# Optimization experiments

Hardware: AMD Instinct MI355X
Metric: run time of the kernel (lower is better)

Reference implementation:

```python
"""Hybrid streaming-encoder trunk: DEPTH layers of parallel head-group token mixing plus a squared-ReLU MLP.

Each layer (pre-RMSNorm, plain residual adds):
  h = x + W_out( GroupRMSNorm( concat[ A(n), B(n), C(n) ] ) ),   n = RMSNorm(x)
  y = h + W_down( relu(W_up RMSNorm(h))^2 )
where one combined input projection of n is split column-wise into
  A: chunked attention (8 heads x 64) over own chunk + 8 previous chunks of 64 frames,
     learned per-head bias indexed by clipped relative distance
  B: short gated convolution (256 ch): Bg * causal_depthwise_conv3(Cg * xh)
  C: gMLP spatial gating (256 ch, 4 groups): u * (tril(W_s) LN(v) + b) in blocks of 128 positions
A final RMSNorm is applied after the last layer.

Inputs:  x (BATCH, SEQ, D_MODEL) float32 plus per-layer parameters stacked on a leading DEPTH axis.
Output:  (BATCH, SEQ, D_MODEL).
"""
import jax, jax.numpy as jnp
from jax import lax
import numpy as np

D_MODEL = 1024
BATCH = 2
SEQ = 16384
DEPTH = 4

CHUNK = 64
LEFT_CHUNKS = 8
BAND = (LEFT_CHUNKS + 1) * CHUNK
ATT_HEAD_DIM = 64
ATT_HEADS = D_MODEL // 128
ATT_WIDTH = ATT_HEADS * ATT_HEAD_DIM
REL_CLIP = 128
CONV_CH = D_MODEL // 4
CONV_K = 3
SG_WIDTH = D_MODEL // 4
SG_GROUPS = 4
SG_GROUP_DIM = SG_WIDTH // SG_GROUPS
SG_BLOCK = 128
GROUP_DIM = 64
MIX_WIDTH = ATT_WIDTH + CONV_CH + SG_WIDTH
N_GROUPS = MIX_WIDTH // GROUP_DIM
IN_WIDTH = 3 * ATT_WIDTH + 3 * CONV_CH + 2 * SG_WIDTH
D_FF = 4 * D_MODEL
EPS = 1e-6


def rms_norm(x, g):
    xf = x.astype(jnp.float32)
    y = xf * lax.rsqrt(jnp.mean(xf * xf, axis=-1, keepdims=True) + EPS)
    return (y * g.astype(jnp.float32)).astype(x.dtype)


def layer_norm(x, g, b):
    xf = x.astype(jnp.float32)
    mu = jnp.mean(xf, axis=-1, keepdims=True)
    var = jnp.mean(jnp.square(xf - mu), axis=-1, keepdims=True)
    y = (xf - mu) * lax.rsqrt(var + EPS)
    return (y * g.astype(jnp.float32) + b.astype(jnp.float32)).astype(x.dtype)


def chunked_rel_attention(q, k, v, rel_bias):
    b, s, h, dh = q.shape
    n_c = s // CHUNK
    qc = q.reshape(b, n_c, CHUNK, h, dh)
    pad = ((0, 0), (LEFT_CHUNKS, 0), (0, 0), (0, 0), (0, 0))
    kp = jnp.pad(k.reshape(b, n_c, CHUNK, h, dh), pad)
    vp = jnp.pad(v.reshape(b, n_c, CHUNK, h, dh), pad)
    kb = jnp.stack([kp[:, j:j + n_c] for j in range(LEFT_CHUNKS + 1)], axis=2).reshape(b, n_c, BAND, h, dh)
    vb = jnp.stack([vp[:, j:j + n_c] for j in range(LEFT_CHUNKS + 1)], axis=2).reshape(b, n_c, BAND, h, dh)
    rel = jnp.arange(CHUNK)[:, None] + LEFT_CHUNKS * CHUNK - jnp.arange(BAND)[None, :]
    idx = jnp.clip(rel, -REL_CLIP, REL_CLIP) + REL_CLIP
    bias = rel_bias.astype(jnp.float32)[:, idx]
    key_chunk = jnp.arange(n_c)[:, None] - LEFT_CHUNKS + jnp.arange(BAND)[None, :] // CHUNK
    valid = key_chunk >= 0
    scores = jnp.einsum('bnqhd,bnkhd->bnhqk', qc, kb).astype(jnp.float32) * (dh ** -0.5)
    scores = scores + bias[None, None]
    scores = jnp.where(valid[None, :, None, None, :], scores, jnp.float32(-1e30))
    p = jax.nn.softmax(scores, axis=-1).astype(v.dtype)
    out = jnp.einsum('bnhqk,bnkhd->bnqhd', p, vb)
    return out.reshape(b, s, h * dh)


def gated_short_conv(bg, cg, xh, conv_w):
    z = cg * xh
    s = z.shape[1]
    zp = jnp.pad(z, ((0, 0), (CONV_K - 1, 0), (0, 0)))
    y = sum(zp[:, j:j + s] * conv_w[j] for j in range(CONV_K))
    return bg * y


def spatial_gating(u, v, ln_g, ln_b, sg_w, sg_b):
    b, s, _ = u.shape
    u = jax.nn.gelu(u, approximate=False)
    v = layer_norm(jax.nn.gelu(v, approximate=False), ln_g, ln_b)
    vb = v.reshape(b, s // SG_BLOCK, SG_BLOCK, SG_GROUPS, SG_GROUP_DIM)
    mask = jnp.tril(jnp.ones((SG_BLOCK, SG_BLOCK), dtype=sg_w.dtype))
    ws = sg_w * mask[None]
    mixed = jnp.einsum('gts,bnsgc->bntgc', ws, vb) + sg_b.T[None, None, :, :, None]
    return u * mixed.reshape(b, s, SG_WIDTH)


def setup_inputs(seed: int = 0) -> dict:
    key = jax.random.key(seed)
    ks = jax.random.split(key, 16)
    f32 = jnp.float32
    nrm = lambda k, shp, sc: jax.random.normal(k, shp, f32) * sc
    return {
        "x": nrm(ks[0], (BATCH, SEQ, D_MODEL), 1.0),
        "mix_norm_g": 1.0 + nrm(ks[1], (DEPTH, D_MODEL), 0.02),
        "w_in": nrm(ks[2], (DEPTH, D_MODEL, IN_WIDTH), D_MODEL ** -0.5),
        "rel_bias": nrm(ks[3], (DEPTH, ATT_HEADS, 2 * REL_CLIP + 1), 0.1),
        "conv_w": nrm(ks[4], (DEPTH, CONV_K, CONV_CH), CONV_K ** -0.5),
        "sg_ln_g": 1.0 + nrm(ks[5], (DEPTH, SG_WIDTH), 0.02),
        "sg_ln_b": nrm(ks[6], (DEPTH, SG_WIDTH), 0.02),
        "sg_w": nrm(ks[7], (DEPTH, SG_GROUPS, SG_BLOCK, SG_BLOCK), 0.5 * SG_BLOCK ** -0.5),
        "sg_b": 1.0 + nrm(ks[8], (DEPTH, SG_GROUPS, SG_BLOCK), 0.02),
        "group_norm_g": 1.0 + nrm(ks[9], (DEPTH, MIX_WIDTH), 0.02),
        "w_out": nrm(ks[10], (DEPTH, MIX_WIDTH, D_MODEL), 0.5 * MIX_WIDTH ** -0.5),
        "mlp_norm_g": 1.0 + nrm(ks[11], (DEPTH, D_MODEL), 0.02),
        "w_up": nrm(ks[12], (DEPTH, D_MODEL, D_FF), D_MODEL ** -0.5),
        "w_down": nrm(ks[13], (DEPTH, D_FF, D_MODEL), 0.5 * D_FF ** -0.5),
        "final_norm_g": 1.0 + nrm(ks[14], (D_MODEL,), 0.02),
    }


def reference(x, mix_norm_g, w_in, rel_bias, conv_w, sg_ln_g, sg_ln_b, sg_w, sg_b,
              group_norm_g, w_out, mlp_norm_g, w_up, w_down, final_norm_g):
    b, s, _ = x.shape
    cuts = np.cumsum([ATT_WIDTH, ATT_WIDTH, ATT_WIDTH, CONV_CH, CONV_CH, CONV_CH, SG_WIDTH])
    for l in range(DEPTH):
        n = rms_norm(x, mix_norm_g[l])
        proj = jnp.einsum('bsd,de->bse', n, w_in[l])
        q, k, v, bg, cg, xh, su, sv = jnp.split(proj, cuts, axis=-1)
        shp = (b, s, ATT_HEADS, ATT_HEAD_DIM)
        y_a = chunked_rel_attention(q.reshape(shp), k.reshape(shp), v.reshape(shp), rel_bias[l])
        y_b = gated_short_conv(bg, cg, xh, conv_w[l])
        y_c = spatial_gating(su, sv, sg_ln_g[l], sg_ln_b[l], sg_w[l], sg_b[l])
        mixed = jnp.concatenate([y_a, y_b, y_c], axis=-1)
        g = group_norm_g[l].reshape(N_GROUPS, GROUP_DIM)
        mixed = rms_norm(mixed.reshape(b, s, N_GROUPS, GROUP_DIM), g).reshape(b, s, MIX_WIDTH)
        x = x + jnp.einsum('bse,ed->bsd', mixed, w_out[l])
        hdn = jnp.einsum('bsd,df->bsf', rms_norm(x, mlp_norm_g[l]), w_up[l])
        hdn = jnp.square(jax.nn.relu(hdn))
        x = x + jnp.einsum('bsf,fd->bsd', hdn, w_down[l])
    return rms_norm(x, final_norm_g)
```

## Files before the change

### kernel.hip

```cpp
#include <hip/hip_runtime.h>
#include <hip/hip_cooperative_groups.h>
#include <cstdio>
#include <cstdint>
namespace cg = cooperative_groups;
namespace pg8 {
#define PG8_LAS __attribute__((address_space(3)))
typedef unsigned short bf16_t;
typedef short bf16x8 __attribute__((ext_vector_type(8)));
typedef float f32x4 __attribute__((ext_vector_type(4)));
typedef unsigned u32x4 __attribute__((ext_vector_type(4)));
constexpr int BM = 256, BK = 64, HALF = 128, HTB = HALF * BK * 2  , STAGE_BYTES = 8 * HTB, NXCD = 8, WGM = 8;

__host__ __device__ __forceinline__ int lds_byte(int r, int c) { const int st = (r >> 4) * 2 + (c >> 5), rr = r & 15, cc = c & 31, ob = rr * 64 + cc * 2; return st * 1024 + (ob ^ (((ob >> 9) & 1) << 5)); }
__host__ __device__ __forceinline__ void stage_rc(int b, int& R, int& C) { const int st = b / 1024, sb = b % 1024, swz = sb ^ (((sb >> 9) & 1) << 5); R = (st >> 1) * 16 + swz / 64; C = (st & 1) * 32 + (swz % 64) / 2; }
__host__ __device__ __forceinline__ int perm32(int rho) { const int n = rho >> 4, i = rho & 15; return 8 * (i >> 2) + 4 * n + (i & 3); }

struct Unit { int pm, pn; };
struct Gemm { const bf16_t* A; const bf16_t* Bt; int M, N, K; };

struct StaticOrder {
    int nM, nN, nwg, G, c;
    __host__ __device__ void init(int M, int N, int G_, int c_) { nM = M / BM; nN = N / BM; nwg = nM * nN; G = G_; c = c_; }
    __host__ __device__ bool next(int i, Unit& u) const {
        const long L = (long)i * G + c; if (L >= nwg) return false;
// ... 41 lines not shown
        const float sc = (MODE == 0 && u.pn < 2) ? qscale : 1.0f; const bool act = (MODE == 0 && u.pn >= 9);
#pragma unroll
        for (int ai = 0; ai < 2; ++ai)
#pragma unroll
            for (int m = 0; m < 4; ++m) { const int ro = ai * HALF + m * 16; const float rs = row_rstd(sbase + soff + ro * 64) * sc; char* rowp = obase + ooff + (size_t)ro * LDC * 2;
#pragma unroll
                for (int bj = 0; bj < 2; ++bj) { f32x4 v0 = acc[ai][bj][m][0] * rs, v1 = acc[ai][bj][m][1] * rs;
                    if (MODE == 0) { if (act) { f32x2 a = gelu_pk((f32x2){v0[0], v0[1]}), b = gelu_pk((f32x2){v0[2], v0[3]}), c = gelu_pk((f32x2){v1[0], v1[1]}), d = gelu_pk((f32x2){v1[2], v1[3]});
                        v0 = (f32x4){a.x, a.y, b.x, b.y}; v1 = (f32x4){c.x, c.y, d.x, d.y}; } }
                    else { v0 = __builtin_elementwise_max(v0, (f32x4){0.f, 0.f, 0.f, 0.f}); v1 = __builtin_elementwise_max(v1, (f32x4){0.f, 0.f, 0.f, 0.f}); v0 = v0 * v0; v1 = v1 * v1; }
                    u32x4 w; w.x = cvtpk(v0[0], v0[1]); w.y = cvtpk(v0[2], v0[3]); w.z = cvtpk(v1[0], v1[1]); w.w = cvtpk(v1[2], v1[3]);
                    *(u32x4*)(rowp + bj * HALF * 2) = w; } }
    }
};
struct EpiRes {
    static constexpr bool PERM = false, AFTER_DRAIN = false;
    bf16_t* xb; float* ss;
    __device__ __forceinline__ void operator()(const f32x4 (&acc)[2][2][4][2], const Unit& u, int wr, int wc, int fr, int fq) const {
        const int rl = wr * 64 + fr;
        unsigned eoff = (unsigned)(rl * 1024 + wc * 32 + 4 * fq) * 2u, soff = (unsigned)(rl * 16 + wc) * 4u;
        asm volatile("" : "+v"(eoff), "+v"(soff));
        char* xbase = (char*)(xb + (size_t)u.pm * BM * 1024 + (size_t)u.pn * BM);
        char* sbase = (char*)ss + (size_t)u.pm * BM * 64 + u.pn * 16;
#pragma unroll
        for (int ai = 0; ai < 2; ++ai)
#pragma unroll
            for (int m = 0; m < 4; ++m) { const int ro = ai * HALF + m * 16; float q = 0.f; u32x2 b[2][2];
#pragma unroll
                for (int bj = 0; bj < 2; ++bj)
#pragma unroll
                    for (int n = 0; n < 2; ++n) b[bj][n] = *(const u32x2*)(xbase + eoff + (ro * 1024 + bj * HALF + n * 16) * 2);
#pragma unroll
                for (int bj = 0; bj < 2; ++bj)
#pragma unroll
                    for (int n = 0; n < 2; ++n) { const u32x2 bw = b[bj][n];
                        const f32x4 bb = (f32x4){__uint_as_float(bw.x << 16), __uint_as_float(bw.x & 0xffff0000u), __uint_as_float(bw.y << 16), __uint_as_float(bw.y & 0xffff0000u)};
                        const f32x4 o = bb + acc[ai][bj][m][n];
                        u32x2 w; w.x = cvtpk(o[0], o[1]); w.y = cvtpk(o[2], o[3]); *(u32x2*)(xbase + eoff + (ro * 1024 + bj * HALF + n * 16) * 2) = w;
                        q += (o[0] * o[0] + o[1] * o[1]) + (o[2] * o[2] + o[3] * o[3]); }
                q += __shfl_xor(q, 16); q += __shfl_xor(q, 32);
                if (fq == 0) *(float*)(sbase + soff + ro * 64) = q; }
    }
};
template <class Epi, class Sched, bool ALIGN_EPI = false, bool SP2 = false>
__device__ __forceinline__ void gemm_phase(PG8_LAS unsigned char* lds, const Gemm g, const Sched& S, const Epi& E) {
    int tid_ = threadIdx.x; asm volatile("" : "+v"(tid_));
    const int tid = tid_, wid = __builtin_amdgcn_readfirstlane(tid >> 6), lane = tid & 63, wr = wid >> 2, wc = wid & 3, fr = lane & 15, fq = lane >> 4;
    const int K = g.K, nt = K / BK;
    unsigned voffA[2], voffB[2];
#pragma unroll
    for (int i = 0; i < 2; ++i) { int R, C; stage_rc(tid * 16 + i * 8192, R, C); const int Rb = Epi::PERM ? ((R & ~31) + perm32(R & 31)) : R;
        voffA[i] = (unsigned)(R * K + C) * 2u; voffB[i] = (unsigned)(Rb * K + C) * 2u; }
    const size_t kstep = (size_t)(BK * 2);
    const size_t hstep = (size_t)HALF * K * 2;
    const size_t tstep = 2 * hstep;
    const unsigned ldsw = (unsigned)wid * 1024u;
    const int aoff = lds_byte(wr * 64 + fr, fq * 8), boff = lds_byte(wc * 32 + fr, fq * 8);
#define PG8_SA(b, h) (((b) * 2 + (h)) * HTB)
#define PG8_SB(b, h) ((4 + (b) * 2 + (h)) * HTB)
#define PG8_STAGE(bufoff, gbase, voff) do { _Pragma("unroll") for (int _i = 0; _i < 2; ++_i) \
        __builtin_amdgcn_global_load_lds((const unsigned*)((const char*)(gbase) + (voff)[_i]), (PG8_LAS unsigned*)(lds + (bufoff) + ldsw + _i * 8192), 16, 0, 0); } while (0)
#define PG8_LDA(dst, b, h) do { _Pragma("unroll") for (int m = 0; m < 4; ++m) _Pragma("unroll") for (int k = 0; k < 2; ++k) dst[m][k] = *(const PG8_LAS bf16x8*)(lds + PG8_SA(b, h) + aoff + m * 2048 + k * 1024); } while (0)
#define PG8_LDB(dst, b, h) do { _Pragma("unroll") for (int n = 0; n < 2; ++n) _Pragma("unroll") for (int k = 0; k < 2; ++k) dst[n][k] = *(const PG8_LAS bf16x8*)(lds + PG8_SB(b, h) + boff + n * 2048 + k * 1024); } while (0)
#define PG8_MMA(ai, bj, At, Bt) do { __builtin_amdgcn_s_setprio(1); _Pragma("unroll") for (int m = 0; m < 4; ++m) _Pragma("unroll") for (int n = 0; n < 2; ++n) _Pragma("unroll") for (int k = 0; k < 2; ++k) \
        acc[ai][bj][m][n] = __builtin_amdgcn_mfma_f32_16x16x32_bf16(Bt[n][k], At[m][k], acc[ai][bj][m][n], 0, 0, 0); __builtin_amdgcn_s_setprio(0); } while (0)
#define PG8_WAIT_V(n) asm volatile("s_waitcnt vmcnt(" #n ")" ::: "memory")
#define PG8_WAIT_L(n) asm volatile("s_waitcnt lgkmcnt(" #n ")" ::: "memory")
#define PG8_BAR __builtin_amdgcn_s_barrier()
#define PG8_SCHED __builtin_amdgcn_sched_barrier(0)
    Unit cur, nxt; int ui = 0;
    if (!S.next(0, cur)) return;
    f32x4 acc[2][2][4][2];
#pragma unroll
    for (int a = 0; a < 2; ++a)
#pragma unroll
        for (int b = 0; b < 2; ++b)
#pragma unroll
            for (int m = 0; m < 4; ++m)
#pragma unroll
                for (int n = 0; n < 2; ++n) acc[a][b][m][n] = (f32x4){0.f, 0.f, 0.f, 0.f};
    bf16x8 At[4][2], B0[2][2], B1[2][2];
    const char* cA = (const char*)g.A + (size_t)cur.pm * tstep; const char* cB = (const char*)g.Bt + (size_t)cur.pn * tstep;
    S.a_ready(cur);
    if constexpr (SP2) {
        PG8_STAGE(PG8_SB(0, 0), cB, voffB); PG8_STAGE(PG8_SB(0, 1), cB + hstep, voffB); PG8_STAGE(PG8_SA(0, 0), cA, voffA); PG8_STAGE(PG8_SA(0, 1), cA + hstep, voffA);
        if (wr == 1) PG8_BAR;
        PG8_WAIT_V(2); PG8_BAR;
        PG8_STAGE(PG8_SB(1, 0), cB + kstep, voffB); PG8_STAGE(PG8_SA(1, 0), cA + kstep, voffA); PG8_STAGE(PG8_SB(1, 1), cB + hstep + kstep, voffB);
        PG8_WAIT_V(6); PG8_BAR;
    } else {
        PG8_STAGE(PG8_SB(0, 0), cB, voffB); PG8_STAGE(PG8_SA(0, 0), cA, voffA); PG8_STAGE(PG8_SB(0, 1), cB + hstep, voffB); PG8_STAGE(PG8_SA(0, 1), cA + hstep, voffA);
        if (wr == 1) PG8_BAR;
        PG8_WAIT_V(4); PG8_BAR;
        PG8_STAGE(PG8_SB(1, 0), cB + kstep, voffB); PG8_STAGE(PG8_SA(1, 0), cA + kstep, voffA); PG8_STAGE(PG8_SB(1, 1), cB + hstep + kstep, voffB);
        PG8_WAIT_V(6); PG8_BAR;
    }
    for (;;) {
        const bool has_next = S.next(ui + 1, nxt);
        const char* nA = has_next ? (const char*)g.A + (size_t)nxt.pm * tstep : cA; const char* nB = has_next ? (const char*)g.Bt + (size_t)nxt.pn * tstep : cB;
        for (int t = 0; t < nt; t += 2) {
            const bool last = (t == nt - 2);
            const char* a1 = cA + (size_t)(t + 1) * kstep;
            const char* a2 = last ? nA : cA + (size_t)(t + 2) * kstep; const char* b2 = last ? nB : cB + (size_t)(t + 2) * kstep;
            const char* a3 = a2 + kstep; const char* b3 = b2 + kstep;
            if (last && has_next) S.a_ready(nxt);
            if constexpr (SP2) {
            PG8_LDB(B0, 0, 0); PG8_LDB(B1, 0, 1); PG8_SCHED; PG8_LDA(At, 0, 0); PG8_STAGE(PG8_SA(1, 1), a1 + hstep, voffA);
            PG8_WAIT_V(8); PG8_WAIT_L(0); PG8_BAR; PG8_MMA(0, 0, At, B0); PG8_MMA(0, 1, At, B1); PG8_BAR; PG8_SCHED;
            PG8_LDA(At, 0, 1); PG8_STAGE(PG8_SB(0, 0), b2, voffB); PG8_STAGE(PG8_SB(0, 1), b2 + hstep, voffB); PG8_STAGE(PG8_SA(0, 0), a2, voffA);
            PG8_WAIT_V(8); PG8_WAIT_L(0); PG8_BAR; PG8_MMA(1, 0, At, B0); PG8_MMA(1, 1, At, B1); PG8_BAR; PG8_SCHED;
            PG8_LDB(B0, 1, 0); PG8_LDB(B1, 1, 1); PG8_SCHED; PG8_LDA(At, 1, 0); PG8_STAGE(PG8_SA(0, 1), a2 + hstep, voffA);
            PG8_WAIT_V(8); PG8_WAIT_L(0); PG8_BAR; PG8_MMA(0, 0, At, B0); PG8_MMA(0, 1, At, B1); PG8_BAR; PG8_SCHED;
            PG8_LDA(At, 1, 1); PG8_STAGE(PG8_SB(1, 0), b3, voffB); PG8_STAGE(PG8_SB(1, 1), b3 + hstep, voffB); PG8_STAGE(PG8_SA(1, 0), a3, voffA);
            PG8_WAIT_V(8); PG8_WAIT_L(0); PG8_BAR; PG8_MMA(1, 0, At, B0); PG8_MMA(1, 1, At, B1); PG8_BAR; PG8_SCHED;
            } else {
            PG8_LDB(B0, 0, 0); PG8_SCHED; PG8_LDA(At, 0, 0); PG8_STAGE(PG8_SA(1, 1), a1 + hstep, voffA);
            PG8_WAIT_L(8); PG8_BAR; PG8_WAIT_L(0); PG8_MMA(0, 0, At, B0); PG8_BAR; PG8_SCHED;
            PG8_LDB(B1, 0, 1); PG8_STAGE(PG8_SB(0, 0), b2, voffB);
            PG8_BAR; PG8_WAIT_L(0); PG8_MMA(0, 1, At, B1); PG8_BAR;
            PG8_LDA(At, 0, 1); PG8_STAGE(PG8_SA(0, 0), a2, voffA);
            PG8_BAR; PG8_WAIT_L(0); PG8_MMA(1, 0, At, B0); PG8_BAR; PG8_SCHED;
            PG8_STAGE(PG8_SB(0, 1), b2 + hstep, voffB);
            PG8_WAIT_V(6); PG8_BAR; PG8_MMA(1, 1, At, B1); PG8_BAR;
            PG8_LDB(B0, 1, 0); PG8_SCHED; PG8_LDA(At, 1, 0); PG8_STAGE(PG8_SA(0, 1), a2 + hstep, voffA);
            PG8_WAIT_L(8); PG8_BAR; PG8_WAIT_L(0); PG8_MMA(0, 0, At, B0); PG8_BAR; PG8_SCHED;
            PG8_LDB(B1, 1, 1); PG8_STAGE(PG8_SB(1, 0), b3, voffB);
            PG8_BAR; PG8_WAIT_L(0); PG8_MMA(0, 1, At, B1); PG8_BAR;
            PG8_LDA(At, 1, 1); PG8_STAGE(PG8_SA(1, 0), a3, voffA);
            PG8_BAR; PG8_WAIT_L(0); PG8_MMA(1, 0, At, B0); PG8_BAR; PG8_SCHED;
            PG8_STAGE(PG8_SB(1, 1), b3 + hstep, voffB);
            PG8_WAIT_V(6); PG8_BAR; PG8_MMA(1, 1, At, B1); PG8_BAR;
            }
        }
        if constexpr (ALIGN_EPI) { if (wr == 0) PG8_BAR; }
        if constexpr (!Epi::AFTER_DRAIN) { E(acc, cur, wr, wc, fr, fq); S.done(cur); }
        if (!has_next) break;
#pragma unroll
        for (int a = 0; a < 2; ++a)
#pragma unroll
            for (int b = 0; b < 2; ++b)
#pragma unroll
                for (int m = 0; m < 4; ++m)
#pragma unroll
                    for (int n = 0; n < 2; ++n) acc[a][b][m][n] = (f32x4){0.f, 0.f, 0.f, 0.f};
        cur = nxt; cA = nA; cB = nB; ++ui;
        if constexpr (ALIGN_EPI) { if (wr == 1) PG8_BAR; }
    }
    PG8_WAIT_V(0);
    if constexpr (!ALIGN_EPI) { if (wr == 0) PG8_BAR; }
    PG8_BAR;
    if constexpr (Epi::AFTER_DRAIN) { E.fused(acc, cur, wr, wc, fr, fq, lds, wid, lane); S.done(cur); }
#undef PG8_SA
#undef PG8_SB
#undef PG8_STAGE
#undef PG8_LDA
#undef PG8_LDB
#undef PG8_MMA
#undef PG8_WAIT_V
#undef PG8_WAIT_L
#undef PG8_BAR
#undef PG8_SCHED
}
}

constexpr int BATCH = 2, SEQ = 16384, DM = 1024, DEPTH = 4, M_TOK = BATCH * SEQ;
constexpr int PW = 2816;
constexpr int COL_K = 512, COL_V = 1024, COL_BG = 1536, COL_CG = 1792, COL_XH = 2048, COL_SU = 2304, COL_SV = 2560;
constexpr int DFF = 4096, NCHUNK = SEQ / 64;
constexpr float LOG2E = 1.4426950408889634f;
constexpr float QSCALE = 0.125f * LOG2E;
constexpr float EPS = 1e-6f;

#define LAS __attribute__((address_space(3)))
typedef unsigned short bf16;
typedef short bf16x8 __attribute__((ext_vector_type(8)));
typedef short s16x4 __attribute__((ext_vector_type(4)));
typedef float f32x4 __attribute__((ext_vector_type(4)));
typedef float f32x2 __attribute__((ext_vector_type(2)));
typedef unsigned u32x4 __attribute__((ext_vector_type(4)));
typedef unsigned u32x2 __attribute__((ext_vector_type(2)));
using pg8::cvtpk;

__device__ __forceinline__ float bf_lo(unsigned w) { return __uint_as_float(w << 16); }
__device__ __forceinline__ float bf_hi(unsigned w) { return __uint_as_float(w & 0xffff0000u); }
__device__ __forceinline__ s16x4 tr_read(const LAS unsigned char* p) { return __builtin_bit_cast(s16x4, __builtin_amdgcn_ds_read_tr16_b64_v4i16((LAS s16x4*)p)); }
__device__ __forceinline__ bf16x8 cat8(s16x4 lo, s16x4 hi) { return __builtin_shufflevector(lo, hi, 0, 1, 2, 3, 4, 5, 6, 7); }
#define MFMA16(a, b, c) __builtin_amdgcn_mfma_f32_16x16x32_bf16((a), (b), (c), 0, 0, 0)

constexpr int VP = 144;
constexpr int ATT_WAVE_LDS = 64 * VP + 1040;
__device__ __forceinline__ void att_load_k(bf16x8 (&k)[4][2], const bf16* kb, int fr, int fq) {
#pragma unroll
    for (int kt = 0; kt < 4; ++kt)
#pragma unroll
        for (int ks = 0; ks < 2; ++ks) k[kt][ks] = *(const bf16x8*)(kb + (size_t)(kt * 16 + fr) * PW + ks * 32 + fq * 8);
}
__device__ __forceinline__ void att_load_v(u32x4 (&v)[8], const bf16* vb, int lane) {
#pragma unroll
    for (int i = 0; i < 8; ++i) v[i] = *(const u32x4*)(vb + (size_t)(i * 8 + (lane >> 3)) * PW + (lane & 7) * 8);
}
__device__ __forceinline__ void att_store_v(LAS unsigned char* Vl, const u32x4 (&v)[8], int lane) {
#pragma unroll
    for (int i = 0; i < 8; ++i) *(LAS u32x4*)(Vl + (i * 8 + (lane >> 3)) * VP + (lane & 7) * 16) = v[i];
}
__device__ __forceinline__ void attn_item(const bf16* proj, bf16* mixed, const float* relb, int b, int c, int hg, LAS unsigned char* lds, int wid, int lane) {
    const int h = hg * 4 + (wid >> 1), qh = wid & 1, fr = lane & 15, fq = lane >> 4;
    LAS unsigned char* Vl = lds + wid * ATT_WAVE_LDS;
    LAS float* tb = (LAS float*)(Vl + 64 * VP);
    const size_t tokq = (size_t)b * SEQ + (size_t)c * 64 + qh * 32;
    bf16x8 qf[2][2];
#pragma unroll
    for (int qt = 0; qt < 2; ++qt)
#pragma unroll
        for (int ks = 0; ks < 2; ++ks) qf[qt][ks] = *(const bf16x8*)(proj + (tokq + qt * 16 + fr) * PW + h * 64 + ks * 32 + fq * 8);
    for (int i = lane; i < 257; i += 64) tb[i] = relb[h * 257 + i] * LOG2E;
    float mrun[2] = {-1e30f, -1e30f}, lrun[2] = {0.f, 0.f};
    f32x4 o[4][2];
#pragma unroll
    for (int dt = 0; dt < 4; ++dt)
#pragma unroll
        for (int qt = 0; qt < 2; ++qt) o[dt][qt] = (f32x4){0.f, 0.f, 0.f, 0.f};
    const int j0 = (c < 8) ? 8 - c : 0;
    const bf16* kbase = proj + ((size_t)b * SEQ) * PW + COL_K + h * 64;
    bf16x8 kf[4][2]; u32x4 vn[8];
    { const bf16* kb = kbase + (size_t)(c - 8 + j0) * 64 * PW; att_load_k(kf, kb, fr, fq); att_load_v(vn, kb + (COL_V - COL_K), lane); }
    att_store_v(Vl, vn, lane);
    asm volatile("" ::: "memory");
    const int iq0 = qh * 32 + fr;
    for (int j = j0; j <= 8; ++j) {
        bf16x8 kn[4][2];
        { const int jn = (j < 8) ? j + 1 : 8; const bf16* kb = kbase + (size_t)(c - 8 + jn) * 64 * PW; att_load_k(kn, kb, fr, fq); att_load_v(vn, kb + (COL_V - COL_K), lane); }
        f32x4 s[4][2];
#pragma unroll
        for (int kt = 0; kt < 4; ++kt)
#pragma unroll
            for (int qt = 0; qt < 2; ++qt) { f32x4 a = (f32x4){0.f, 0.f, 0.f, 0.f}; a = MFMA16(kf[kt][0], qf[qt][0], a); a = MFMA16(kf[kt][1], qf[qt][1], a); s[kt][qt] = a; }
        if (j <= 5) { const float bc = tb[256];
#pragma unroll
            for (int kt = 0; kt < 4; ++kt)
#pragma unroll
                for (int qt = 0; qt < 2; ++qt) s[kt][qt] = s[kt][qt] + bc;
        } else { const int cb = 512 - 64 * j;
#pragma unroll
            for (int kt = 0; kt < 4; ++kt)
#pragma unroll
                for (int qt = 0; qt < 2; ++qt)
#pragma unroll
                    for (int r = 0; r < 4; ++r) { int rel = (iq0 + qt * 16) - (kt * 16 + 4 * fq + r) + cb; rel = rel < -128 ? -128 : (rel > 128 ? 128 : rel); s[kt][qt][r] += tb[rel + 128]; }
        }
        bf16x8 pf[2][2];
#pragma unroll
        for (int qt = 0; qt < 2; ++qt) {
            float mx = s[0][qt][0];
#pragma unroll
            for (int kt = 0; kt < 4; ++kt)
#pragma unroll
                for (int r = 0; r < 4; ++r) mx = fmaxf(mx, s[kt][qt][r]);
            mx = fmaxf(mx, __shfl_xor(mx, 16)); mx = fmaxf(mx, __shfl_xor(mx, 32));
            const float mn = fmaxf(mrun[qt], mx), al = __builtin_amdgcn_exp2f(mrun[qt] - mn); mrun[qt] = mn;
            float ps = 0.f;
#pragma unroll
            for (int kt = 0; kt < 4; ++kt)
#pragma unroll
                for (int r = 0; r < 4; ++r) { const float p = __builtin_amdgcn_exp2f(s[kt][qt][r] - mn); s[kt][qt][r] = p; ps += p; }
            lrun[qt] = lrun[qt] * al + ps;
#pragma unroll
            for (int dt = 0; dt < 4; ++dt) o[dt][qt] = o[dt][qt] * al;
#pragma unroll
            for (int s2 = 0; s2 < 2; ++s2) { u32x4 w; w.x = cvtpk(s[2 * s2][qt][0], s[2 * s2][qt][1]); w.y = cvtpk(s[2 * s2][qt][2], s[2 * s2][qt][3]);
                w.z = cvtpk(s[2 * s2 + 1][qt][0], s[2 * s2 + 1][qt][1]); w.w = cvtpk(s[2 * s2 + 1][qt][2], s[2 * s2 + 1][qt][3]); pf[qt][s2] = __builtin_bit_cast(bf16x8, w); }
        }
        const LAS unsigned char* vrd = Vl + (4 * fq + (fr >> 2)) * VP + (lane & 3) * 8;
#pragma unroll
        for (int s2 = 0; s2 < 2; ++s2)
#pragma unroll
            for (int dt = 0; dt < 4; ++dt) {
                const s16x4 lo = tr_read(vrd + (32 * s2) * VP + dt * 32), hi = tr_read(vrd + (32 * s2 + 16) * VP + dt * 32);
                const bf16x8 vf = cat8(lo, hi);
#pragma unroll
                for (int qt = 0; qt < 2; ++qt) o[dt][qt] = MFMA16(vf, pf[qt][s2], o[dt][qt]);
            }
        asm volatile("" ::: "memory");
        att_store_v(Vl, vn, lane);
        asm volatile("" ::: "memory");
#pragma unroll
        for (int kt = 0; kt < 4; ++kt)
#pragma unroll
            for (int ks = 0; ks < 2; ++ks) kf[kt][ks] = kn[kt][ks];
    }
#pragma unroll
    for (int qt = 0; qt < 2; ++qt) {
        float l = lrun[qt]; l += __shfl_xor(l, 16); l += __shfl_xor(l, 32);
        const float inv = 1.0f / l; float q = 0.f;
#pragma unroll
        for (int dt = 0; dt < 4; ++dt) { o[dt][qt] = o[dt][qt] * inv; const f32x4 v = o[dt][qt]; q += (v[0] * v[0] + v[1] * v[1]) + (v[2] * v[2] + v[3] * v[3]); }
        q += __shfl_xor(q, 16); q += __shfl_xor(q, 32);
        const float rs = __builtin_amdgcn_rsqf(q * (1.0f / 64.0f) + EPS);
        bf16* op = mixed + (tokq + qt * 16 + fr) * DM + h * 64 + 4 * fq;
#pragma unroll
        for (int dt = 0; dt < 4; ++dt) { const f32x4 v = o[dt][qt] * rs; u32x2 w; w.x = cvtpk(v[0], v[1]); w.y = cvtpk(v[2], v[3]); *(u32x2*)(op + dt * 16) = w; }
    }
}

__device__ __forceinline__ void unpack8(float (&f)[8], u32x4 w) { f[0] = bf_lo(w.x); f[1] = bf_hi(w.x); f[2] = bf_lo(w.y); f[3] = bf_hi(w.y); f[4] = bf_lo(w.z); f[5] = bf_hi(w.z); f[6] = bf_lo(w.w); f[7] = bf_hi(w.w); }
__device__ __forceinline__ void conv_item(const bf16* proj, bf16* mixed, const float* cw, int item, int tid) {
    const int oc = tid & 31, c0 = oc * 8;
    float w0[8], w1[8], w2[8];
#pragma unroll
    for (int i = 0; i < 8; ++i) { w0[i] = cw[c0 + i]; w1[i] = cw[256 + c0 + i]; w2[i] = cw[512 + c0 + i]; }
#pragma unroll 1
    for (int pass = 0; pass < 4; ++pass) {
        const int t = item * 64 + pass * 16 + (tid >> 5), ts = t & (SEQ - 1);
        const bf16* rp = proj + (size_t)t * PW + c0;
        float bg[8], z[8], y[8], a[8], x[8];
        unpack8(bg, *(const u32x4*)(rp + COL_BG));
        unpack8(a, *(const u32x4*)(rp + COL_CG)); unpack8(x, *(const u32x4*)(rp + COL_XH));
#pragma unroll
        for (int i = 0; i < 8; ++i) y[i] = w2[i] * (a[i] * x[i]);
        if (ts >= 1) { unpack8(a, *(const u32x4*)(rp - PW + COL_CG)); unpack8(x, *(const u32x4*)(rp - PW + COL_XH));
#pragma unroll
            for (int i = 0; i < 8; ++i) y[i] += w1[i] * (a[i] * x[i]); }
        if (ts >= 2) { unpack8(a, *(const u32x4*)(rp - 2 * PW + COL_CG)); unpack8(x, *(const u32x4*)(rp - 2 * PW + COL_XH));
#pragma unroll
            for (int i = 0; i < 8; ++i) y[i] += w0[i] * (a[i] * x[i]); }
        float q = 0.f;
#pragma unroll
        for (int i = 0; i < 8; ++i) { z[i] = bg[i] * y[i]; q += z[i] * z[i]; }
        q += __shfl_xor(q, 1); q += __shfl_xor(q, 2); q += __shfl_xor(q, 4);
        const float rs = __builtin_amdgcn_rsqf(q * (1.0f / 64.0f) + EPS);
        u32x4 w; w.x = cvtpk(z[0] * rs, z[1] * rs); w.y = cvtpk(z[2] * rs, z[3] * rs); w.z = cvtpk(z[4] * rs, z[5] * rs); w.w = cvtpk(z[6] * rs, z[7] * rs);
        *(u32x4*)(mixed + (size_t)t * DM + 512 + c0) = w;
    }
}

constexpr int GP = 544;
__device__ __forceinline__ void gate_item(const bf16* proj, bf16* mixed, const float* lng, const float* lnb, const bf16* wsb, const float* sgb, int blk, LAS unsigned char* lds, int tid, int wid, int lane) {
    const size_t tok0 = (size_t)blk * 128;
    { const int tk = tid >> 2, part = tid & 3;
        const bf16* rp = proj + (tok0 + tk) * PW + COL_SV + part * 64;
        float x[64];
#pragma unroll
        for (int i = 0; i < 8; ++i) { float f[8]; unpack8(f, *(const u32x4*)(rp + i * 8));
#pragma unroll
            for (int k = 0; k < 8; ++k) x[i * 8 + k] = f[k]; }
        float sm = 0.f;
#pragma unroll
        for (int i = 0; i < 64; ++i) sm += x[i];
        sm += __shfl_xor(sm, 1); sm += __shfl_xor(sm, 2);
        const float mu = sm * (1.0f / 256.0f); float q = 0.f;
#pragma unroll
        for (int i = 0; i < 64; ++i) { x[i] -= mu; q += x[i] * x[i]; }
        q += __shfl_xor(q, 1); q += __shfl_xor(q, 2);
        const float rs = __builtin_amdgcn_rsqf(q * (1.0f / 256.0f) + EPS);
        LAS unsigned char* wp = lds + tk * GP + part * 128;
#pragma unroll
        for (int i = 0; i < 8; ++i) { const f32x4 g0 = *(const f32x4*)(lng + part * 64 + i * 8), g1 = *(const f32x4*)(lng + part * 64 + i * 8 + 4), b0 = *(const f32x4*)(lnb + part * 64 + i * 8), b1 = *(const f32x4*)(lnb + part * 64 + i * 8 + 4);
            u32x4 w; w.x = cvtpk(x[i * 8 + 0] * rs * g0[0] + b0[0], x[i * 8 + 1] * rs * g0[1] + b0[1]); w.y = cvtpk(x[i * 8 + 2] * rs * g0[2] + b0[2], x[i * 8 + 3] * rs * g0[3] + b0[3]);
            w.z = cvtpk(x[i * 8 + 4] * rs * g1[0] + b1[0], x[i * 8 + 5] * rs * g1[1] + b1[1]); w.w = cvtpk(x[i * 8 + 6] * rs * g1[2] + b1[2], x[i * 8 + 7] * rs * g1[3] + b1[3]);
            *(LAS u32x4*)(wp + i * 16) = w; }
    }
    __syncthreads();
    {
        const int g = wid >> 1, th = wid & 1, fr = lane & 15, fq = lane >> 4;
        f32x4 acc[4][4];
#pragma unroll
        for (int ct = 0; ct < 4; ++ct)
#pragma unroll
            for (int tt = 0; tt < 4; ++tt) acc[ct][tt] = (f32x4){0.f, 0.f, 0.f, 0.f};
        const int nks = th ? 4 : 2;
        const LAS unsigned char* vrd = lds + (8 * fq + (fr >> 2)) * GP + g * 128 + (lane & 3) * 8;
        const bf16* wrow = wsb + ((size_t)g * 128 + th * 64 + fr) * 128 + 8 * fq;
#pragma unroll 1
        for (int ks = 0; ks < nks; ++ks) {
            bf16x8 vf[4];
#pragma unroll
            for (int ct = 0; ct < 4; ++ct) { const s16x4 lo = tr_read(vrd + (32 * ks) * GP + ct * 32), hi = tr_read(vrd + (32 * ks + 4) * GP + ct * 32); vf[ct] = cat8(lo, hi); }
#pragma unroll
            for (int tt = 0; tt < 4; ++tt) { const bf16x8 wf = *(const bf16x8*)(wrow + (size_t)(tt * 16) * 128 + ks * 32);
#pragma unroll
                for (int ct = 0; ct < 4; ++ct) acc[ct][tt] = MFMA16(vf[ct], wf, acc[ct][tt]); }
        }
#pragma unroll
        for (int tt = 0; tt < 4; ++tt) { const int t = th * 64 + tt * 16 + fr; const float bias = sgb[g * 128 + t];
            const bf16* up = proj + (tok0 + t) * PW + COL_SU + g * 64 + 4 * fq; float q = 0.f; f32x4 v[4];
#pragma unroll
            for (int ct = 0; ct < 4; ++ct) { const u32x2 uw = *(const u32x2*)(up + ct * 16); const f32x4 uu = (f32x4){bf_lo(uw.x), bf_hi(uw.x), bf_lo(uw.y), bf_hi(uw.y)};
                v[ct] = uu * (acc[ct][tt] + bias); q += (v[ct][0] * v[ct][0] + v[ct][1] * v[ct][1]) + (v[ct][2] * v[ct][2] + v[ct][3] * v[ct][3]); }
            q += __shfl_xor(q, 16); q += __shfl_xor(q, 32);
            const float rs = __builtin_amdgcn_rsqf(q * (1.0f / 64.0f) + EPS);
            bf16* op = mixed + (tok0 + t) * DM + 768 + g * 64 + 4 * fq;
#pragma unroll
            for (int ct = 0; ct < 4; ++ct) { const f32x4 r = v[ct] * rs; u32x2 w; w.x = cvtpk(r[0], r[1]); w.y = cvtpk(r[2], r[3]); *(u32x2*)(op + ct * 16) = w; }
        }
    }
    __syncthreads();
}

constexpr size_t MiB = 1u << 20;
constexpr size_t SZ_WIN = (size_t)PW * DM * 2, SZ_WOUT = (size_t)DM * DM * 2, SZ_WUP = (size_t)DFF * DM * 2, SZ_WDN = (size_t)DM * DFF * 2, SZ_WSG = (size_t)4 * 128 * 128 * 2;
constexpr size_t WS_WIN = 0;
constexpr size_t WS_WOUT = WS_WIN + DEPTH * SZ_WIN;
constexpr size_t WS_WUP = WS_WOUT + DEPTH * SZ_WOUT;
constexpr size_t WS_WDN = WS_WUP + DEPTH * SZ_WUP;
constexpr size_t WS_WSG = WS_WDN + DEPTH * SZ_WDN;
constexpr size_t WS_SS = WS_WSG + DEPTH * SZ_WSG;
constexpr size_t WS_XB = WS_SS + (size_t)M_TOK * 16 * 4;
constexpr size_t WS_PROJ = WS_XB + (size_t)M_TOK * DM * 2;
constexpr size_t WS_MIX = WS_PROJ + (size_t)M_TOK * PW * 2;
constexpr size_t WS_HDN = WS_PROJ;
constexpr size_t WS_CTL = WS_HDN + (size_t)M_TOK * DFF * 2, CTL_BYTES = 65536;
constexpr size_t WS_END = WS_CTL + CTL_BYTES;
static_assert(WS_MIX + (size_t)M_TOK * DM * 2 <= WS_CTL, "hdn covers proj + mixed");
static_assert(WS_WOUT % 256 == 0 && WS_WUP % 256 == 0 && WS_WDN % 256 == 0 && WS_WSG % 256 == 0 && WS_SS % 256 == 0 && WS_XB % 256 == 0 && WS_PROJ % 256 == 0 && WS_MIX % 256 == 0, "alignment");

constexpr int NWAVES = 8;
constexpr int LDS_BYTES = 132096;
static_assert(8 * ATT_WAVE_LDS <= 131072 && 128 * GP <= 131072, "LDS map");

#define XB_TMO      128
#define XB_XCNT(j)  (256  + 64 * (j))
#define XB_XSUB(j)  (1280 + 64 * (j))
#define XB_XGEN(j)  (2304 + 64 * (j))
#define XB_TOP      3328
#define XB_TOPGEN   3392
#define XCD_BAR_WORDS 3456
#define XB_SPIN_CAP (1u << 18)

__device__ __forceinline__ unsigned xb_ld(unsigned* p)              { return __hip_atomic_load(p, __ATOMIC_RELAXED, __HIP_MEMORY_SCOPE_AGENT); }
__device__ __forceinline__ unsigned xb_add(unsigned* p, unsigned v) { return __hip_atomic_fetch_add(p, v, __ATOMIC_RELAXED, __HIP_MEMORY_SCOPE_AGENT); }
__device__ __forceinline__ unsigned xb_xcc_id() { return (unsigned)__builtin_amdgcn_s_getreg((3 << 11) | 20) & 0xFu; }
#define XB_SPIN(cond, bar) do { unsigned _sp = 0; while (cond) { __builtin_amdgcn_s_sleep(1); \
    if ((++_sp & 255u) == 0u) { if (xb_ld(&(bar)[XB_TMO])) break; if (_sp > XB_SPIN_CAP) { atomicAdd(&(bar)[XB_TMO], 1u); break; } } } } while (0)

struct XcdBarrier {
    unsigned* bar; unsigned x;
    volatile LAS unsigned* st;
};

__device__ __forceinline__ XcdBarrier xcd_barrier_post(unsigned* bar, volatile LAS unsigned* st) {
    XcdBarrier b; b.bar = bar; b.x = xb_xcc_id(); b.st = st;
    if (threadIdx.x == 0) (void)xb_add(&bar[XB_XCNT(b.x)], 1u);
    return b;
}
__device__ __forceinline__ void xcd_barrier_complete(unsigned* bar, unsigned x, unsigned& nloc, unsigned& nx) {
    const unsigned G = gridDim.x * gridDim.y * gridDim.z;
    unsigned sum, cnt, mine, sp = 0u;
    for (;;) {
        sum = 0u; cnt = 0u; mine = 0u;
#pragma unroll
        for (unsigned j = 0; j < 16; ++j) { const unsigned c = xb_ld(&bar[XB_XCNT(j)]); sum += c; cnt += (c > 0u) ? 1u : 0u; mine = (j == x) ? c : mine; }
        if (sum == G) break;
        __builtin_amdgcn_s_sleep(1);
        if ((++sp & 255u) == 0u) { if (xb_ld(&bar[XB_TMO])) break; if (sp > XB_SPIN_CAP) { atomicAdd(&bar[XB_TMO], 1u); break; } }
    }
    nloc = mine > 0u ? mine : 1u; nx = cnt > 0u ? cnt : 1u;
}

__device__ __forceinline__ void xcd_barrier(const XcdBarrier& b) {
    asm volatile("s_waitcnt vmcnt(0)" ::: "memory");
    __syncthreads();
    if (threadIdx.x == 0) {
        unsigned* bar = b.bar;
        __builtin_amdgcn_s_waitcnt(0);
        unsigned nloc = b.st[0], nx = b.st[1];
        if (nloc == 0u) { xcd_barrier_complete(bar, b.x, nloc, nx); b.st[0] = nloc; b.st[1] = nx; }
        const unsigned old = xb_add(&bar[XB_XSUB(b.x)], 1u);
        const unsigned gen = old / nloc;
        if (old + 1u == (gen + 1u) * nloc) {
            __builtin_amdgcn_fence(__ATOMIC_RELEASE, "agent");
            asm volatile("s_waitcnt vmcnt(0)" ::: "memory");
            const unsigned og = xb_add(&bar[XB_TOP], 1u);
            const unsigned tg = og / nx;
            if (og + 1u == (tg + 1u) * nx) xb_add(&bar[XB_TOPGEN], 1u);
            else XB_SPIN(xb_ld(&bar[XB_TOPGEN]) == tg, bar);
            __builtin_amdgcn_fence(__ATOMIC_ACQUIRE, "agent");
            xb_add(&bar[XB_XGEN(b.x)], 1u);
            asm volatile("s_waitcnt vmcnt(0)" ::: "memory");
        } else {
            XB_SPIN(xb_ld(&bar[XB_XGEN(b.x)]) == gen, bar);
            __builtin_amdgcn_fence(__ATOMIC_ACQUIRE, "agent");
            asm volatile("s_waitcnt vmcnt(0)" ::: "memory");
        }
    }
    __syncthreads();
}

__device__ __forceinline__ unsigned f2bf(float f) { unsigned u = __builtin_bit_cast(unsigned, f); return (u + 0x7fffu + ((u >> 16) & 1u)) >> 16; }
__device__ __forceinline__ unsigned pk2(float lo, float hi) { return f2bf(lo) | (f2bf(hi) << 16); }
__device__ __forceinline__ float wave_sum(float v) {
#pragma unroll
    for (int o = 1; o < 64; o <<= 1) v += __shfl_xor(v, o);
    return v;
}
__device__ __forceinline__ void p0_transpose_item(const float* W, const float* gain, int K, int N, bf16* WT, LAS float* scr, int item, int lane) {
    const int nblk = N / 32, kb = item / nblk, nb = item % nblk, k0 = 64 * kb, n0 = 32 * nb;
#pragma unroll 8
    for (int i = 0; i < 32; ++i) { const int kk = 2 * i + (lane >> 5); const float gsc = gain ? gain[k0 + kk] : 1.0f; scr[kk * 33 + (lane & 31)] = W[(size_t)(k0 + kk) * N + n0 + (lane & 31)] * gsc; }
    asm volatile("s_waitcnt lgkmcnt(0)" ::: "memory");
    const int c = lane & 7;
#pragma unroll
    for (int j = 0; j < 4; ++j) { const int n = (lane >> 3) + 8 * j; const LAS float* s = scr + (8 * c) * 33 + n;
        u32x4 o; o.x = pk2(s[0 * 33], s[1 * 33]); o.y = pk2(s[2 * 33], s[3 * 33]); o.z = pk2(s[4 * 33], s[5 * 33]); o.w = pk2(s[6 * 33], s[7 * 33]);
        *(u32x4*)(WT + (size_t)(n0 + n) * K + k0 + 8 * c) = o; }
    asm volatile("s_waitcnt lgkmcnt(0)" ::: "memory");
}

struct Args { const float* in[15]; float* out; unsigned char* ws; };

__global__ void __launch_bounds__(NWAVES * 64, 2) trunk_fwd(Args args) {
    extern __shared__ __attribute__((aligned(16))) unsigned char lds_raw[];
    cg::grid_group grid = cg::this_grid();
    LAS unsigned char* lds = (LAS unsigned char*)lds_raw;
    const int G = gridDim.x, bx = blockIdx.x;
    const int vcu = (G % 8 == 0) ? (bx % 8) * (G / 8) + bx / 8 : bx;
    unsigned char* ws = args.ws;
    if (threadIdx.x < 64) ((LAS unsigned*)(lds + 131072))[threadIdx.x] = 0u;
    __syncthreads();
    const XcdBarrier bar = xcd_barrier_post((unsigned*)(ws + WS_CTL), (volatile LAS unsigned*)(lds + 131072));
    const float* x_in = args.in[0];
    float* X = args.out;
    bf16* XB = (bf16*)(ws + WS_XB); float* SS = (float*)(ws + WS_SS);
    bf16* PROJ = (bf16*)(ws + WS_PROJ); bf16* MIXB = (bf16*)(ws + WS_MIX); bf16* HDN = (bf16*)(ws + WS_HDN);

    {
        int tid = threadIdx.x; asm volatile("" : "+v"(tid)); const int lane = tid & 63, wid = __builtin_amdgcn_readfirstlane(tid >> 6);
        LAS float* scr = (LAS float*)(lds + wid * 16384);
        const int gw = vcu * NWAVES + wid, NGW = G * NWAVES;
        constexpr int I_IN = (DM / 64) * (PW / 32), I_OUT = (DM / 64) * (DM / 32), I_UP = (DM / 64) * (DFF / 32), I_DN = (DFF / 64) * (DM / 32), I_L = I_IN + I_OUT + I_UP + I_DN;
        for (int it = gw; it < DEPTH * I_L; it += NGW) {
            const int l = it / I_L; int r = it % I_L;
            if (r < I_IN) { p0_transpose_item(args.in[2] + (size_t)l * DM * PW, args.in[1] + l * DM, DM, PW, (bf16*)(ws + WS_WIN + l * SZ_WIN), scr, r, lane); continue; } r -= I_IN;
            if (r < I_OUT) { p0_transpose_item(args.in[10] + (size_t)l * DM * DM, args.in[9] + l * DM, DM, DM, (bf16*)(ws + WS_WOUT + l * SZ_WOUT), scr, r, lane); continue; } r -= I_OUT;
            if (r < I_UP) { p0_transpose_item(args.in[12] + (size_t)l * DM * DFF, args.in[11] + l * DM, DM, DFF, (bf16*)(ws + WS_WUP + l * SZ_WUP), scr, r, lane); continue; } r -= I_UP;
            p0_transpose_item(args.in[13] + (size_t)l * DFF * DM, nullptr, DFF, DM, (bf16*)(ws + WS_WDN + l * SZ_WDN), scr, r, lane);
        }
        { const float* sw = args.in[7]; bf16* wsg = (bf16*)(ws + WS_WSG);
            for (int i = bx * 512 + tid; i < DEPTH * 4 * 128 * 128 / 2; i += G * 512) { const int e = 2 * i, t = (e >> 7) & 127, s = e & 127; const f32x2 v = *(const f32x2*)(sw + e);
                ((unsigned*)wsg)[i] = pk2(s <= t ? v.x : 0.f, (s + 1) <= t ? v.y : 0.f); } }
        for (int m = gw; m < M_TOK; m += NGW) {
            const f32x4* xr = (const f32x4*)(x_in + (size_t)m * DM) + lane; unsigned long long* o8 = (unsigned long long*)(XB + (size_t)m * DM) + lane; float q = 0.f;
#pragma unroll
            for (int j = 0; j < 4; ++j) { const f32x4 v = xr[64 * j]; q += (v.x * v.x + v.y * v.y) + (v.z * v.z + v.w * v.w); o8[64 * j] = (unsigned long long)pk2(v.x, v.y) | ((unsigned long long)pk2(v.z, v.w) << 32); }
            q = wave_sum(q);
            if (lane < 16) SS[(size_t)m * 16 + lane] = (lane == 0) ? q : 0.f;
        }
    }
    grid.sync();

#pragma unroll 1
    for (int l = 0; l < DEPTH; ++l) {
        {
            pg8::Gemm g{XB, (const bf16*)(ws + WS_WIN + l * SZ_WIN), M_TOK, PW, DM}; pg8::StaticOrder S; S.init(M_TOK, PW, G, bx);
            pg8::EpiAct<0, PW> E{PROJ, SS, QSCALE};
            pg8::gemm_phase<pg8::EpiAct<0, PW>, pg8::StaticOrder, true, true>(lds, g, S, E);
        }
        xcd_barrier(bar);
#ifndef REP_P2
#define REP_P2 1
#endif
#pragma unroll 1
        for (int rep = 0; rep < REP_P2; ++rep) {
            int tid = threadIdx.x; asm volatile("" : "+v"(tid));
            const int lane = tid & 63, wid = __builtin_amdgcn_readfirstlane(tid >> 6);
            const float* relb = args.in[3] + (size_t)l * 8 * 257;
            for (int u = vcu; u < BATCH * 2 * NCHUNK; u += G) { const int c = u % NCHUNK, bh = u / NCHUNK; attn_item(PROJ, MIXB, relb, bh >> 1, c, bh & 1, lds, wid, lane); }
            for (int u = bx; u < M_TOK / 64; u += G) conv_item(PROJ, MIXB, args.in[4] + (size_t)l * 3 * 256, u, tid);
            __syncthreads();
            for (int u = bx; u < M_TOK / 128; u += G)
                gate_item(PROJ, MIXB, args.in[5] + l * 256, args.in[6] + l * 256, (const bf16*)(ws + WS_WSG + l * SZ_WSG), args.in[8] + l * 512, u, lds, tid, wid, lane);
        }
        xcd_barrier(bar);
        {
            pg8::Gemm g{MIXB, (const bf16*)(ws + WS_WOUT + l * SZ_WOUT), M_TOK, DM, DM}; pg8::StaticOrder S; S.init(M_TOK, DM, G, bx);
            pg8::EpiRes E{XB, SS};
            pg8::gemm_phase<pg8::EpiRes, pg8::StaticOrder, true, true>(lds, g, S, E);
        }
        xcd_barrier(bar);
        {
            pg8::Gemm g{XB, (const bf16*)(ws + WS_WUP + l * SZ_WUP), M_TOK, DFF, DM}; pg8::StaticOrder S; S.init(M_TOK, DFF, G, bx);
            pg8::EpiAct<1, DFF> E{HDN, SS, 1.0f};
            pg8::gemm_phase<pg8::EpiAct<1, DFF>, pg8::StaticOrder, true, true>(lds, g, S, E);
        }
        xcd_barrier(bar);
        {
            pg8::Gemm g{HDN, (const bf16*)(ws + WS_WDN + l * SZ_WDN), M_TOK, DM, DFF}; pg8::StaticOrder S; S.init(M_TOK, DM, G, bx);
            pg8::EpiRes E{XB, SS};
            pg8::gemm_phase<pg8::EpiRes, pg8::StaticOrder, true, true>(lds, g, S, E);
        }
        xcd_barrier(bar);
    }
    {
        int tidf = threadIdx.x; asm volatile("" : "+v"(tidf)); const int lane = tidf & 63, wid = __builtin_amdgcn_readfirstlane(tidf >> 6);
        const int gw = vcu * NWAVES + wid, NGW = G * NWAVES; const f32x4* gp = (const f32x4*)args.in[14] + lane;
        for (int m = gw; m < M_TOK; m += NGW) {
            f32x4* xr = (f32x4*)(X + (size_t)m * DM) + lane; const u32x2* br = (const u32x2*)(XB + (size_t)m * DM) + lane; f32x4 v[4]; float q = 0.f;
#pragma unroll
            for (int j = 0; j < 4; ++j) { const u32x2 w = br[64 * j]; v[j] = (f32x4){bf_lo(w.x), bf_hi(w.x), bf_lo(w.y), bf_hi(w.y)}; q += (v[j].x * v[j].x + v[j].y * v[j].y) + (v[j].z * v[j].z + v[j].w * v[j].w); }
            const float rs = 1.0f / sqrtf(wave_sum(q) * (1.0f / DM) + EPS);
#pragma unroll
            for (int j = 0; j < 4; ++j) xr[64 * j] = v[j] * rs * gp[64 * j];
        }
    }
}

extern "C" void kernel_launch(void* const* d_in, const int* in_sizes, int n_in, void* d_out, int out_size, void* d_ws, size_t ws_size, hipStream_t stream) {
    static int grid = 0;
    if (grid == 0) {
        if (n_in != 15 || in_sizes[0] != M_TOK * DM || out_size != M_TOK * DM || ws_size < WS_END) { fprintf(stderr, "kernel_launch: unexpected shapes (n_in %d, in0 %d, out %d, ws %zu < %zu); nothing launched\n", n_in, n_in > 0 ? in_sizes[0] : -1, out_size, ws_size, (size_t)WS_END); grid = -1; return; }
        int dev = 0, cus = 0, per_cu = 0;
        if (hipGetDevice(&dev) != hipSuccess || hipDeviceGetAttribute(&cus, hipDeviceAttributeMultiprocessorCount, dev) != hipSuccess) { grid = -1; return; }
        if (hipFuncSetAttribute((const void*)trunk_fwd, hipFuncAttributeMaxDynamicSharedMemorySize, LDS_BYTES) != hipSuccess) { fprintf(stderr, "kernel_launch: hipFuncSetAttribute failed\n"); grid = -1; return; }
        if (hipOccupancyMaxActiveBlocksPerMultiprocessor(&per_cu, (const void*)trunk_fwd, NWAVES * 64, LDS_BYTES) != hipSuccess || per_cu < 1) { fprintf(stderr, "kernel_launch: occupancy query says %d blocks per CU\n", per_cu); per_cu = 1; }
        (void)hipGetLastError();
        grid = cus * per_cu;
    }
    if (grid < 0) return;
    if (hipMemsetAsync((char*)d_ws + WS_CTL, 0, CTL_BYTES, stream) != hipSuccess) { fprintf(stderr, "kernel_launch: memset failed\n"); return; }
    Args a{};
    for (int i = 0; i < 15; ++i) a.in[i] = (const float*)d_in[i];
    a.out = (float*)d_out; a.ws = (unsigned char*)d_ws;
    void* kargs[] = {&a};
    hipError_t e = hipLaunchCooperativeKernel((const void*)trunk_fwd, dim3(grid), dim3(NWAVES * 64), kargs, LDS_BYTES, stream);
    if (e != hipSuccess) fprintf(stderr, "kernel_launch: cooperative launch failed: %s (grid %d)\n", hipGetErrorString(e), grid);
}
```

Baseline: 4.250 ms.

## Share K/V band tiles across four query chunks per head in attention

Replaces the per-chunk attention work item with a unit covering one head and four consecutive query chunks. K/V tiles for the 12-chunk band are streamed once into a 4-slot LDS ring with async global-to-LDS loads, and each wave pair consumes the tiles relevant to its chunk. This cuts redundant K/V global reads, which previously were repeated for each query chunk's 9-chunk band, and overlaps loading with MFMA work. In exchange it adds block-wide barriers per tile, uses more LDS, and creates fewer, coarser work units, which may hurt load balance.

```diff
diff --git a/kernel.hip b/kernel.hip
--- a/kernel.hip
+++ b/kernel.hip
@@ -367,6 +367,118 @@
     }
 }
 
+constexpr int ATT_SLOT = 16384, ATT_TB_OFF = 4 * ATT_SLOT;
+__device__ __forceinline__ int att_swz(int row) { return (((row >> 1) & 3) << 1) | ((row >> 3) & 1); }
+__device__ __forceinline__ void attn_unit2(const bf16* proj, bf16* mixed, const float* relb, int b, int h, int cq, LAS unsigned char* lds, int tid, int wid, int lane) {
+    const int fr = lane & 15, fq = lane >> 4, ci = wid >> 1, qh = wid & 1;
+    const size_t tokq = (size_t)b * SEQ + (size_t)(cq * 4 + ci) * 64 + qh * 32;
+    LAS float* tb = (LAS float*)(lds + ATT_TB_OFF);
+    for (int i = tid; i < 257; i += 512) tb[i] = relb[h * 257 + i] * LOG2E;
+    bf16x8 qf[2][2];
+#pragma unroll
+    for (int qt = 0; qt < 2; ++qt)
+#pragma unroll
+        for (int ks = 0; ks < 2; ++ks) qf[qt][ks] = *(const bf16x8*)(proj + (tokq + qt * 16 + fr) * PW + h * 64 + ks * 32 + fq * 8);
+    asm volatile("s_waitcnt vmcnt(0) lgkmcnt(0)" ::: "memory");
+    const int srow = 8 * wid + (lane >> 3), sch = (lane & 7) ^ att_swz(srow);
+    const bf16* ksrc = proj + ((long)b * SEQ + (long)(4 * cq - 8) * 64 + srow) * PW + COL_K + h * 64 + sch * 8;
+    const unsigned ldsw = (unsigned)wid * 1024u;
+#define ATT_DMA(t_) do { const int tt_ = (t_) > 11 ? 11 : (t_); const int sl_ = (tt_ & 3) * ATT_SLOT; const bf16* g_ = ksrc + (long)tt_ * 64 * PW; \
+        __builtin_amdgcn_global_load_lds((const unsigned*)g_, (LAS unsigned*)(lds + sl_ + ldsw), 16, 0, 0); \
+        __builtin_amdgcn_global_load_lds((const unsigned*)(g_ + (COL_V - COL_K)), (LAS unsigned*)(lds + sl_ + 8192 + ldsw), 16, 0, 0); } while (0)
+    const int t0 = (cq < 2) ? 8 - 4 * cq : 0;
+    ATT_DMA(t0); ATT_DMA(t0 + 1); ATT_DMA(t0 + 2);
+    float mrun[2] = {-1e30f, -1e30f}, lrun[2] = {0.f, 0.f};
+    f32x4 o[4][2];
+#pragma unroll
+    for (int dt = 0; dt < 4; ++dt)
+#pragma unroll
+        for (int qt = 0; qt < 2; ++qt) o[dt][qt] = (f32x4){0.f, 0.f, 0.f, 0.f};
+    const int iq0 = qh * 32 + fr;
+    const int koff = fr * 128, kswz = att_swz(fr);
+    const int vrow = 4 * fq + (fr >> 2), vswz = att_swz(vrow), voff = vrow * 128 + 8 * (fr & 1), vch = (fr & 3) >> 1;
+#pragma unroll 1
+    for (int t = t0; t < 12; ++t) {
+        asm volatile("s_waitcnt vmcnt(4)" ::: "memory");
+        __builtin_amdgcn_s_barrier();
+        asm volatile("" ::: "memory");
+        ATT_DMA(t + 3);
+        const int j = t - ci;
+        if (j >= 0 && j <= 8) {
+            const LAS unsigned char* Ks = lds + (t & 3) * ATT_SLOT; const LAS unsigned char* Vs = Ks + 8192;
+            f32x4 s[4][2];
+#pragma unroll
+            for (int kt = 0; kt < 4; ++kt) {
+                const bf16x8 k0 = *(const LAS bf16x8*)(Ks + kt * 2048 + koff + (((0 + fq) ^ kswz) << 4)), k1 = *(const LAS bf16x8*)(Ks + kt * 2048 + koff + (((4 + fq) ^ kswz) << 4));
+#pragma unroll
+                for (int qt = 0; qt < 2; ++qt) { f32x4 a = (f32x4){0.f, 0.f, 0.f, 0.f}; a = MFMA16(k0, qf[qt][0], a); a = MFMA16(k1, qf[qt][1], a); s[kt][qt] = a; }
+            }
+            if (j <= 5) { const float bc = tb[256];
+#pragma unroll
+                for (int kt = 0; kt < 4; ++kt)
+#pragma unroll
+                    for (int qt = 0; qt < 2; ++qt) s[kt][qt] = s[kt][qt] + bc;
+            } else { const int cb = 512 - 64 * j;
+#pragma unroll
+                for (int kt = 0; kt < 4; ++kt)
+#pragma unroll
+                    for (int qt = 0; qt < 2; ++qt)
+#pragma unroll
+                        for (int r = 0; r < 4; ++r) { int rel = (iq0 + qt * 16) - (kt * 16 + 4 * fq + r) + cb; rel = rel < -128 ? -128 : (rel > 128 ? 128 : rel); s[kt][qt][r] += tb[rel + 128]; }
+            }
+            bf16x8 pf[2][2];
+#pragma unroll
+            for (int qt = 0; qt < 2; ++qt) {
+                float mx = s[0][qt][0];
+#pragma unroll
+                for (int kt = 0; kt < 4; ++kt)
+#pragma unroll
+                    for (int r = 0; r < 4; ++r) mx = fmaxf(mx, s[kt][qt][r]);
+                mx = fmaxf(mx, __shfl_xor(mx, 16)); mx = fmaxf(mx, __shfl_xor(mx, 32));
+                const float mn = fmaxf(mrun[qt], mx), al = __builtin_amdgcn_exp2f(mrun[qt] - mn); mrun[qt] = mn;
+                float ps = 0.f;
+#pragma unroll
+                for (int kt = 0; kt < 4; ++kt)
+#pragma unroll
+                    for (int r = 0; r < 4; ++r) { const float p = __builtin_amdgcn_exp2f(s[kt][qt][r] - mn); s[kt][qt][r] = p; ps += p; }
+                lrun[qt] = lrun[qt] * al + ps;
+#pragma unroll
+                for (int dt = 0; dt < 4; ++dt) o[dt][qt] = o[dt][qt] * al;
+#pragma unroll
+                for (int s2 = 0; s2 < 2; ++s2) { u32x4 w; w.x = cvtpk(s[2 * s2][qt][0], s[2 * s2][qt][1]); w.y = cvtpk(s[2 * s2][qt][2], s[2 * s2][qt][3]);
+                    w.z = cvtpk(s[2 * s2 + 1][qt][0], s[2 * s2 + 1][qt][1]); w.w = cvtpk(s[2 * s2 + 1][qt][2], s[2 * s2 + 1][qt][3]); pf[qt][s2] = __builtin_bit_cast(bf16x8, w); }
+            }
+#pragma unroll
+            for (int s2 = 0; s2 < 2; ++s2) {
+                s16x4 lo[4], hi[4];
+#pragma unroll
+                for (int dt = 0; dt < 4; ++dt) { const unsigned va = (unsigned)(uintptr_t)(Vs + voff) + (unsigned)(((2 * dt + vch) ^ vswz) << 4);
+                    asm volatile("ds_read_b64_tr_b16 %0, %1 offset:%c2" : "=&v"(lo[dt]) : "v"(va), "i"((32 * s2) * 128) : "memory");
+                    asm volatile("ds_read_b64_tr_b16 %0, %1 offset:%c2" : "=&v"(hi[dt]) : "v"(va), "i"((32 * s2 + 16) * 128) : "memory"); }
+                asm volatile("s_waitcnt lgkmcnt(0)" : "+v"(lo[0]), "+v"(hi[0]), "+v"(lo[1]), "+v"(hi[1]), "+v"(lo[2]), "+v"(hi[2]), "+v"(lo[3]), "+v"(hi[3]) :: "memory");
+#pragma unroll
+                for (int dt = 0; dt < 4; ++dt) { const bf16x8 vf = cat8(lo[dt], hi[dt]);
+#pragma unroll
+                    for (int qt = 0; qt < 2; ++qt) o[dt][qt] = MFMA16(vf, pf[qt][s2], o[dt][qt]); }
+            }
+        }
+    }
+#undef ATT_DMA
+#pragma unroll
+    for (int qt = 0; qt < 2; ++qt) {
+        float l = lrun[qt]; l += __shfl_xor(l, 16); l += __shfl_xor(l, 32);
+        const float inv = 1.0f / l; float q = 0.f;
+#pragma unroll
+        for (int dt = 0; dt < 4; ++dt) { o[dt][qt] = o[dt][qt] * inv; const f32x4 v = o[dt][qt]; q += (v[0] * v[0] + v[1] * v[1]) + (v[2] * v[2] + v[3] * v[3]); }
+        q += __shfl_xor(q, 16); q += __shfl_xor(q, 32);
+        const float rs = __builtin_amdgcn_rsqf(q * (1.0f / 64.0f) + EPS);
+        bf16* op = mixed + (tokq + qt * 16 + fr) * DM + h * 64 + 4 * fq;
+#pragma unroll
+        for (int dt = 0; dt < 4; ++dt) { const f32x4 v = o[dt][qt] * rs; u32x2 w; w.x = cvtpk(v[0], v[1]); w.y = cvtpk(v[2], v[3]); *(u32x2*)(op + dt * 16) = w; }
+    }
+    asm volatile("s_waitcnt vmcnt(0) lgkmcnt(0)" ::: "memory"); __builtin_amdgcn_s_barrier(); asm volatile("" ::: "memory");
+}
+
 __device__ __forceinline__ void unpack8(float (&f)[8], u32x4 w) { f[0] = bf_lo(w.x); f[1] = bf_hi(w.x); f[2] = bf_lo(w.y); f[3] = bf_hi(w.y); f[4] = bf_lo(w.z); f[5] = bf_hi(w.z); f[6] = bf_lo(w.w); f[7] = bf_hi(w.w); }
 __device__ __forceinline__ void conv_item(const bf16* proj, bf16* mixed, const float* cw, int item, int tid) {
     const int oc = tid & 31, c0 = oc * 8;
@@ -628,7 +740,7 @@
             int tid = threadIdx.x; asm volatile("" : "+v"(tid));
             const int lane = tid & 63, wid = __builtin_amdgcn_readfirstlane(tid >> 6);
             const float* relb = args.in[3] + (size_t)l * 8 * 257;
-            for (int u = vcu; u < BATCH * 2 * NCHUNK; u += G) { const int c = u % NCHUNK, bh = u / NCHUNK; attn_item(PROJ, MIXB, relb, bh >> 1, c, bh & 1, lds, wid, lane); }
+            for (int u = vcu; u < BATCH * 8 * (NCHUNK / 4); u += G) { const int cq = u % (NCHUNK / 4), bh = u / (NCHUNK / 4); attn_unit2(PROJ, MIXB, relb, bh >> 3, bh & 7, cq, lds, tid, wid, lane); }
             for (int u = bx; u < M_TOK / 64; u += G) conv_item(PROJ, MIXB, args.in[4] + (size_t)l * 3 * 256, u, tid);
             __syncthreads();
             for (int u = bx; u < M_TOK / 128; u += G)
```

New measurement: 4.119 ms. -3.1%, faster.
